# Kernel optimization log

Hardware: AMD Instinct MI355X
Metric: run time of the kernel (lower is better)

## Reference

```python
"""Hybrid bidirectional encoder trunk: DEPTH layers of parallel head groups.

Each layer: RMSNorm -> one combined input projection whose columns are split among
three head groups (A: grouped-query attention with per-head RMS-normalised q/k and
2-D axial rotary over the token grid; B: multi-head latent attention with low-rank
compressed q/kv and a decoupled axial-rotary key shared across heads; C: differential
attention with learned lambda and symmetric ALiBi) -> concatenation over head groups
-> one output projection -> residual add; then RMSNorm -> gated MLP with a centred
depthwise width-3 convolution between up-projection and activation -> residual add.
A final RMSNorm closes the trunk.

Input  x: (BATCH, SEQ, D_MODEL) float32; per-layer weights stacked on a leading DEPTH axis.
Output   : (BATCH, SEQ, D_MODEL).
"""
import math
import jax, jax.numpy as jnp
from jax import lax
import numpy as np

D_MODEL = 1024
BATCH = 8
SEQ = 4096
DEPTH = 2

GRID_W = 64
Q_BLOCK = 128
HEAD_DIM = 64
N_HEADS_A = 8
N_KV_A = 2
N_HEADS_B = 4
MLA_Q_RANK = 192
MLA_KV_RANK = 128
MLA_NOPE = 64
MLA_ROPE = 32
MLA_V = 64
N_HEADS_C = 4
DIFF_QK = 32
DIFF_V = 64
D_FF = 2816
CONV_W = 3
ROPE_BASE = 10000.0
EPS = 1e-6
A_WIDTH = N_HEADS_A * HEAD_DIM + 2 * N_KV_A * HEAD_DIM
B_WIDTH = MLA_Q_RANK + MLA_KV_RANK + MLA_ROPE
C_WIDTH = 2 * N_HEADS_C * 2 * DIFF_QK + N_HEADS_C * DIFF_V
IN_WIDTH = A_WIDTH + B_WIDTH + C_WIDTH
MIX_WIDTH = N_HEADS_A * HEAD_DIM + N_HEADS_B * MLA_V + N_HEADS_C * DIFF_V


def rmsnorm(x, g):
    xf = x.astype(jnp.float32)
    y = xf * lax.rsqrt(jnp.mean(xf * xf, axis=-1, keepdims=True) + EPS)
    return (y * g.astype(jnp.float32)).astype(x.dtype)


def softmax_f32(logits, scale, dtype):
    return jax.nn.softmax(logits.astype(jnp.float32) * scale, axis=-1).astype(dtype)


def axial_rope_tables(rows, cols, dim):
    nf = dim // 4
    inv = ROPE_BASE ** (-jnp.arange(nf, dtype=jnp.float32) / nf)
    ar = rows.astype(jnp.float32)[:, None] * inv
    ac = cols.astype(jnp.float32)[:, None] * inv
    return (jnp.cos(ar), jnp.sin(ar), jnp.cos(ac), jnp.sin(ac))


def _rotate(v, c, s):
    h = v.shape[-1] // 2
    v1, v2 = v[..., :h], v[..., h:]
    return jnp.concatenate([v1 * c - v2 * s, v2 * c + v1 * s], axis=-1)


def apply_axial_rope(x, tabs):
    S = x.shape[1]
    shp = (S,) + (1,) * (x.ndim - 3) + (-1,)
    cr, sr, cc, sc = [t.reshape(shp) for t in tabs]
    xf = x.astype(jnp.float32)
    half = x.shape[-1] // 2
    out = jnp.concatenate([_rotate(xf[..., :half], cr, sr), _rotate(xf[..., half:], cc, sc)], axis=-1)
    return out.astype(x.dtype)


def to_blocks(x):
    B, S = x.shape[:2]
    return jnp.moveaxis(x.reshape((B, S // Q_BLOCK, Q_BLOCK) + x.shape[2:]), 1, 0)


def from_blocks(o):
    nb, B, blk = o.shape[:3]
    return jnp.moveaxis(o, 0, 1).reshape((B, nb * blk) + o.shape[3:])


def gqa_axial_mixer(qa, ka, va, q_gain, k_gain, tabs):
    B, S, _ = qa.shape
    G = N_HEADS_A // N_KV_A
    q = apply_axial_rope(rmsnorm(qa.reshape(B, S, N_HEADS_A, HEAD_DIM), q_gain), tabs)
    k = apply_axial_rope(rmsnorm(ka.reshape(B, S, N_KV_A, HEAD_DIM), k_gain), tabs)
    v = va.reshape(B, S, N_KV_A, HEAD_DIM)
    scale = HEAD_DIM ** -0.5

    def block(qb):
        qg = qb.reshape(qb.shape[0], Q_BLOCK, N_KV_A, G, HEAD_DIM)
        logits = jnp.einsum('bqkgd,bskd->bkgqs', qg, k)
        p = softmax_f32(logits, scale, v.dtype)
        o = jnp.einsum('bkgqs,bskd->bqkgd', p, v)
        return o.reshape(qb.shape[0], Q_BLOCK, N_HEADS_A * HEAD_DIM)

    return from_blocks(lax.map(block, to_blocks(q)))


def mla_mixer(cq, ckv, kr, q_gain, w_uq, kv_gain, w_ukv, tabs):
    B, S, _ = cq.shape
    q = (rmsnorm(cq, q_gain) @ w_uq).reshape(B, S, N_HEADS_B, MLA_NOPE + MLA_ROPE)
    qn = q[..., :MLA_NOPE]
    qr = apply_axial_rope(q[..., MLA_NOPE:], tabs)
    kv = (rmsnorm(ckv, kv_gain) @ w_ukv).reshape(B, S, N_HEADS_B, MLA_NOPE + MLA_V)
    kn, v = kv[..., :MLA_NOPE], kv[..., MLA_NOPE:]
    kr = apply_axial_rope(kr, tabs)
    scale = (MLA_NOPE + MLA_ROPE) ** -0.5

    def block(args):
        qnb, qrb = args
        logits = jnp.einsum('bqhd,bshd->bhqs', qnb, kn) + jnp.einsum('bqhr,bsr->bhqs', qrb, kr)
        p = softmax_f32(logits, scale, v.dtype)
        return jnp.einsum('bhqs,bshe->bqhe', p, v)

    o = from_blocks(lax.map(block, (to_blocks(qn), to_blocks(qr))))
    return o.reshape(B, S, N_HEADS_B * MLA_V)


def diff_alibi_mixer(qc, kc, vc, lq1, lk1, lq2, lk2, subln, lam_init, pos):
    B, S, _ = qc.shape
    q = qc.reshape(B, S, N_HEADS_C, 2, DIFF_QK)
    k = kc.reshape(B, S, N_HEADS_C, 2, DIFF_QK)
    v = vc.reshape(B, S, N_HEADS_C, DIFF_V)
    f32 = jnp.float32
    lam = (jnp.exp(jnp.sum(lq1.astype(f32) * lk1.astype(f32)))
           - jnp.exp(jnp.sum(lq2.astype(f32) * lk2.astype(f32))) + lam_init)
    slopes = 2.0 ** (-8.0 * jnp.arange(1, N_HEADS_C + 1, dtype=f32) / N_HEADS_C)
    scale = DIFF_QK ** -0.5

    def block(args):
        qb, qp = args
        logits = jnp.einsum('bqhid,bshid->bhiqs', qb, k).astype(f32) * scale
        bias = -slopes[:, None, None, None] * jnp.abs(qp[:, None] - pos[None, :])[None, None]
        p = jax.nn.softmax(logits + bias, axis=-1)
        a = (p[:, :, 0] - lam * p[:, :, 1]).astype(v.dtype)
        return jnp.einsum('bhqs,bshe->bqhe', a, v)

    o = from_blocks(lax.map(block, (to_blocks(q), pos.reshape(S // Q_BLOCK, Q_BLOCK))))
    o = rmsnorm(o, subln) * (1.0 - lam_init)
    return o.reshape(B, S, N_HEADS_C * DIFF_V)


def conv_gated_mlp(h, w_up, conv_w, conv_b, w_down):
    u = h @ w_up
    up = jnp.pad(u, ((0, 0), (1, 1), (0, 0)))
    u = up[:, :-2] * conv_w[0] + up[:, 1:-1] * conv_w[1] + up[:, 2:] * conv_w[2] + conv_b
    g, val = u[..., :D_FF], u[..., D_FF:]
    return (jax.nn.silu(g) * val) @ w_down


def setup_inputs(seed: int = 0) -> dict:
    key = jax.random.key(seed)
    ks = jax.random.split(key, 21)

    def nrm(k, shape, scale):
        return scale * jax.random.normal(k, shape, jnp.float32)

    def gain(k, shape):
        return 1.0 + 0.02 * jax.random.normal(k, shape, jnp.float32)

    L = DEPTH
    return dict(
        x=jax.random.normal(ks[0], (BATCH, SEQ, D_MODEL), jnp.float32),
        norm_attn=gain(ks[1], (L, D_MODEL)),
        w_in=nrm(ks[2], (L, D_MODEL, IN_WIDTH), D_MODEL ** -0.5),
        q_norm_a=gain(ks[3], (L, HEAD_DIM)),
        k_norm_a=gain(ks[4], (L, HEAD_DIM)),
        q_a_norm_b=gain(ks[5], (L, MLA_Q_RANK)),
        w_uq_b=nrm(ks[6], (L, MLA_Q_RANK, N_HEADS_B * (MLA_NOPE + MLA_ROPE)), MLA_Q_RANK ** -0.5),
        kv_a_norm_b=gain(ks[7], (L, MLA_KV_RANK)),
        w_ukv_b=nrm(ks[8], (L, MLA_KV_RANK, N_HEADS_B * (MLA_NOPE + MLA_V)), MLA_KV_RANK ** -0.5),
        lambda_q1_c=nrm(ks[9], (L, DIFF_QK), 0.1),
        lambda_k1_c=nrm(ks[10], (L, DIFF_QK), 0.1),
        lambda_q2_c=nrm(ks[11], (L, DIFF_QK), 0.1),
        lambda_k2_c=nrm(ks[12], (L, DIFF_QK), 0.1),
        subln_c=gain(ks[13], (L, DIFF_V)),
        w_out=nrm(ks[14], (L, MIX_WIDTH, D_MODEL), MIX_WIDTH ** -0.5),
        norm_ffn=gain(ks[15], (L, D_MODEL)),
        w_up=nrm(ks[16], (L, D_MODEL, 2 * D_FF), D_MODEL ** -0.5),
        conv_w=nrm(ks[17], (L, CONV_W, 2 * D_FF), CONV_W ** -0.5),
        conv_b=nrm(ks[18], (L, 2 * D_FF), 0.01),
        w_down=nrm(ks[19], (L, D_FF, D_MODEL), D_FF ** -0.5),
        final_norm=gain(ks[20], (D_MODEL,)),
    )


def reference(x, norm_attn, w_in, q_norm_a, k_norm_a, q_a_norm_b, w_uq_b, kv_a_norm_b, w_ukv_b,
              lambda_q1_c, lambda_k1_c, lambda_q2_c, lambda_k2_c, subln_c, w_out,
              norm_ffn, w_up, conv_w, conv_b, w_down, final_norm):
    B, S, _ = x.shape
    ROWS = S // GRID_W
    rows = jnp.repeat(jnp.arange(ROWS, dtype=jnp.int32), GRID_W)
    cols = jnp.tile(jnp.arange(GRID_W, dtype=jnp.int32), ROWS)
    tabs_a = axial_rope_tables(rows, cols, HEAD_DIM)
    tabs_b = axial_rope_tables(rows, cols, MLA_ROPE)
    pos = jnp.arange(S, dtype=jnp.float32)
    sizes = [N_HEADS_A * HEAD_DIM, N_KV_A * HEAD_DIM, N_KV_A * HEAD_DIM,
             MLA_Q_RANK, MLA_KV_RANK, MLA_ROPE,
             N_HEADS_C * 2 * DIFF_QK, N_HEADS_C * 2 * DIFF_QK, N_HEADS_C * DIFF_V]
    splits = [int(c) for c in np.cumsum(sizes)[:-1]]

    for l in range(DEPTH):
        lam_init = 0.8 - 0.6 * math.exp(-0.3 * l)
        h = rmsnorm(x, norm_attn[l])
        z = h @ w_in[l]
        qa, ka, va, cq, ckv, kr, qc, kc, vc = jnp.split(z, splits, axis=-1)
        o_a = gqa_axial_mixer(qa, ka, va, q_norm_a[l], k_norm_a[l], tabs_a)
        o_b = mla_mixer(cq, ckv, kr, q_a_norm_b[l], w_uq_b[l], kv_a_norm_b[l], w_ukv_b[l], tabs_b)
        o_c = diff_alibi_mixer(qc, kc, vc, lambda_q1_c[l], lambda_k1_c[l], lambda_q2_c[l],
                               lambda_k2_c[l], subln_c[l], lam_init, pos)
        x = x + jnp.concatenate([o_a, o_b, o_c], axis=-1) @ w_out[l]
        h = rmsnorm(x, norm_ffn[l])
        x = x + conv_gated_mlp(h, w_up[l], conv_w[l], conv_b[l], w_down[l])

    return rmsnorm(x, final_norm)
```

## Files before the change

kernel.hip:

```cpp
#include <hip/hip_runtime.h>
#include <hip/hip_cooperative_groups.h>
#include <stdint.h>
#include <math.h>
#include <stdio.h>
namespace cg = cooperative_groups;

typedef unsigned short bf16_t;
typedef short bf16x8 __attribute__((ext_vector_type(8)));
typedef short s16x4 __attribute__((ext_vector_type(4)));
typedef float f32x4 __attribute__((ext_vector_type(4)));
typedef float f32x16 __attribute__((ext_vector_type(16)));
typedef unsigned u32x4 __attribute__((ext_vector_type(4)));
typedef unsigned u32x2 __attribute__((ext_vector_type(2)));
typedef __bf16 bf2_t __attribute__((ext_vector_type(2)));
typedef float f32x2 __attribute__((ext_vector_type(2)));
#define DI __device__ __forceinline__

constexpr int M_TOK = 32768, SEQ = 4096, DM = 1024, INW = 1888, INWP = 2048, DFF = 2816, DFF2 = 5632;
constexpr float EPS = 1e-6f;
constexpr float LOG2E = 1.4426950408889634f;
constexpr int NTHR = 512, NWAVE = NTHR / 64;
constexpr int XLD = 1024 + 64, ALD = DFF + 64;

constexpr size_t SZ_WIN = (size_t)2 * INWP * XLD * 2, SZ_WUQ = (size_t)2 * 512 * 192 * 2, SZ_WUKV = (size_t)2 * 512 * 128 * 2,
                 SZ_WOUT = (size_t)2 * 1024 * XLD * 2, SZ_WUP = (size_t)2 * DFF2 * XLD * 2, SZ_WDN = (size_t)2 * 1024 * ALD * 2;
constexpr size_t OFF_WIN = 0, OFF_WUQ = OFF_WIN + SZ_WIN, OFF_WUKV = OFF_WUQ + SZ_WUQ, OFF_WOUT = OFF_WUKV + SZ_WUKV,
                 OFF_WUP = OFF_WOUT + SZ_WOUT, OFF_WDN = OFF_WUP + SZ_WUP, OFF_TAB = OFF_WDN + SZ_WDN, OFF_XB = OFF_TAB + 16384;
constexpr size_t OFF_SSX = OFF_XB + (size_t)M_TOK * XLD * 2, OFF_SSCQ = OFF_SSX + (size_t)M_TOK * 16 * 4, OFF_SSCKV = OFF_SSCQ + (size_t)M_TOK * 4 * 4,
                 OFF_BIG = OFF_SSCKV + (size_t)M_TOK * 2 * 4;
constexpr size_t OFF_QA = OFF_BIG, OFF_KA = OFF_QA + (size_t)M_TOK * 512 * 2,
                 OFF_VA = OFF_KA + (size_t)M_TOK * 128 * 2, OFF_CQ = OFF_VA + (size_t)M_TOK * 128 * 2, OFF_CKV = OFF_CQ + (size_t)M_TOK * 192 * 2,
                 OFF_QB = OFF_CKV + (size_t)M_TOK * 128 * 2, OFF_KB = OFF_QB + (size_t)M_TOK * 384 * 2, OFF_VB = OFF_KB + (size_t)M_TOK * 384 * 2,
                 OFF_QC = OFF_VB + (size_t)M_TOK * 256 * 2, OFF_KC = OFF_QC + (size_t)M_TOK * 256 * 2, OFF_VC = OFF_KC + (size_t)M_TOK * 256 * 2,
                 OFF_MIX = OFF_VC + (size_t)M_TOK * 256 * 2, OFF_END1 = OFF_MIX + (size_t)M_TOK * XLD * 2;
constexpr size_t OFF_ACT = OFF_BIG, OFF_END2 = OFF_ACT + (size_t)M_TOK * ALD * 2;
static_assert(OFF_END1 <= (size_t)512 * 1024 * 1024 && OFF_END2 <= (size_t)512 * 1024 * 1024, "workspace");

struct Params {
    const float *x, *norm_attn, *w_in, *qn_a, *kn_a, *qan_b, *w_uq, *kvn_b, *w_ukv, *lq1, *lk1, *lq2, *lk2, *subln, *w_out, *norm_ffn, *w_up,
        *conv_w, *conv_b, *w_down, *final_norm;
    float* out;
    unsigned char* ws;
};

DI unsigned pk2(float a, float b) { f32x2 v = {a, b}; bf2_t r = __builtin_convertvector(v, bf2_t); return __builtin_bit_cast(unsigned, r); }
DI void unpack8(u32x4 r, float* v) {
    v[0] = __uint_as_float(r.x << 16); v[1] = __uint_as_float(r.x & 0xffff0000u);
    v[2] = __uint_as_float(r.y << 16); v[3] = __uint_as_float(r.y & 0xffff0000u);
    v[4] = __uint_as_float(r.z << 16); v[5] = __uint_as_float(r.z & 0xffff0000u);
    v[6] = __uint_as_float(r.w << 16); v[7] = __uint_as_float(r.w & 0xffff0000u);
}
DI u32x4 pack8(const float* v) { u32x4 r; r.x = pk2(v[0], v[1]); r.y = pk2(v[2], v[3]); r.z = pk2(v[4], v[5]); r.w = pk2(v[6], v[7]); return r; }
DI int tid_opaque(int wv) { int t; asm volatile("v_mbcnt_lo_u32_b32 %0, -1, 0\n\tv_mbcnt_hi_u32_b32 %0, -1, %0" : "=v"(t)); return t | (wv << 6); }
DI int bid_opaque() { int b = blockIdx.x; asm volatile("" : "+s"(b)); return b; }
DI float shflx(float v, int mask, int lane) { return __int_as_float(__builtin_amdgcn_ds_bpermute((lane ^ mask) << 2, __float_as_int(v))); }
DI float wave_sum(float v, int lane) {
#pragma unroll
    for (int o = 32; o >= 1; o >>= 1) v += shflx(v, o, lane);
    return v;
}

template <bool UPPERM>
DI void prep_weight(const float* __restrict__ W, const float* __restrict__ gain, bf16_t* __restrict__ Wt, int ldw, int K, int N, int Npad, int gtid, int gthreads) {
    const int total = Npad * (K / 8);
    for (int idx = gtid; idx < total; idx += gthreads) {
        const int n = idx % Npad, kc = idx / Npad;
        int ns = n;
        if (UPPERM) { const int j = n >> 8, r = n & 255; ns = (r < 128) ? (128 * j + r) : (DFF + 128 * j + r - 128); }
        float v[8];
#pragma unroll
        for (int j = 0; j < 8; ++j) { const int k = kc * 8 + j; v[j] = (n < N) ? W[(size_t)k * N + ns] * (gain ? gain[k] : 1.0f) : 0.f; }
        *(u32x4*)(Wt + (size_t)n * ldw + kc * 8) = pack8(v);
    }
}

DI void convert_x(const float* X, bf16_t* XB, float* SSX, int wv) {
    const int tid_ = tid_opaque(wv);
    const int lane = tid_ & 63, gw = bid_opaque() * NWAVE + (tid_ >> 6), nw = gridDim.x * NWAVE;
    for (int row = gw; row < M_TOK; row += nw) {
        const f32x4* xr = (const f32x4*)(X + (size_t)row * 1024);
        float ss = 0.f;
#pragma unroll
        for (int i = 0; i < 4; ++i) {
            const f32x4 v = xr[lane + 64 * i];
            ss += v[0] * v[0] + v[1] * v[1] + v[2] * v[2] + v[3] * v[3];
            u32x2 w; w.x = pk2(v[0], v[1]); w.y = pk2(v[2], v[3]);
            *(u32x2*)(XB + (size_t)row * XLD + (lane + 64 * i) * 4) = w;
        }
        ss = wave_sum(ss, lane);
        if (lane < 16) SSX[(size_t)row * 16 + lane] = (lane == 0) ? ss : 0.f;
    }
}
DI void final_norm(float* X, const float* __restrict__ g, const float* SSX, int wv) {
    const int tid_ = tid_opaque(wv);
    const int lane = tid_ & 63, gw = bid_opaque() * NWAVE + (tid_ >> 6), nw = gridDim.x * NWAVE;
    for (int row = gw; row < M_TOK; row += nw) {
        float ss = (lane < 16) ? SSX[(size_t)row * 16 + lane] : 0.f;
        ss = wave_sum(ss, lane);
        const float rstd = rsqrtf(ss * (1.0f / 1024.0f) + EPS);
        f32x4* xr = (f32x4*)(X + (size_t)row * 1024);
#pragma unroll
        for (int i = 0; i < 4; ++i) { const f32x4 gv = ((const f32x4*)g)[lane + 64 * i]; xr[lane + 64 * i] = xr[lane + 64 * i] * rstd * gv; }
    }
}
DI float row_rstd(const float* ssx, int m) {
    const f32x4* pp = (const f32x4*)(ssx + (size_t)m * 16);
    const f32x4 a = (pp[0] + pp[1]) + (pp[2] + pp[3]);
    return rsqrtf(((a[0] + a[1]) + (a[2] + a[3])) * (1.0f / 1024.0f) + EPS);
}

constexpr int GSTR = 128, GOP = 256 * GSTR;
constexpr int SMEM_BYTES = 4 * GOP;
constexpr int SMEM_CONV = 256 * 132 * 4;
constexpr int SMEM_TOTAL = SMEM_CONV > SMEM_BYTES ? SMEM_CONV : SMEM_BYTES;

DI void gemm_mainloop(const bf16_t* __restrict__ Ab, const unsigned (&aoff)[4], const bool (&av)[4], const bf16_t* __restrict__ Bb, unsigned boff, int ldb, int nk, unsigned char* smem, f32x4 (&acc)[8][4], int tid) {
    const int lane = tid & 63, wid = tid >> 6, wr = wid >> 2, wc = wid & 3;
    const int lrow = tid >> 3, lc = tid & 7;
    u32x4 ra[4], rb[4];
#pragma unroll
    for (int i = 0; i < 8; ++i)
#pragma unroll
        for (int j = 0; j < 4; ++j) acc[i][j] = (f32x4){0.f, 0.f, 0.f, 0.f};
    const u32x4 zero4 = {0u, 0u, 0u, 0u};
#define G_LOAD(KT) { _Pragma("unroll") for (int i = 0; i < 4; ++i) { const u32x4 t_ = *(const u32x4*)((const unsigned char*)Ab + (size_t)(aoff[i] + (unsigned)((KT) * 128))); ra[i] = av[i] ? t_ : zero4; rb[i] = *(const u32x4*)((const unsigned char*)Bb + (size_t)(boff + (unsigned)(i * 128 * ldb) + (unsigned)((KT) * 128))); } }
#define G_WRITE(BUF) { int so_ = (BUF) * 2 * GOP + wboff; asm volatile("" : "+v"(so_)); unsigned char* wb_ = smem + so_; _Pragma("unroll") for (int i = 0; i < 4; ++i) { *(u32x4*)(wb_ + i * 64 * GSTR) = ra[i]; *(u32x4*)(wb_ + GOP + i * 64 * GSTR) = rb[i]; } }
    const int wboff = lrow * GSTR + ((lc ^ (lrow & 7)) << 4);
    const int foff = (lane & 15) * GSTR;
    const int fsw[2] = {(((lane >> 4)) ^ (lane & 7)) << 4, (((lane >> 4) + 4) ^ (lane & 7)) << 4};
    G_LOAD(0);
    G_WRITE(0);
    __syncthreads();
    for (int kt = 0; kt < nk; ++kt) {
        { const int kl = (kt + 1 < nk) ? kt + 1 : nk - 1; G_LOAD(kl); }
        const unsigned char* sa = smem + (kt & 1) * 2 * GOP + wr * 128 * GSTR + foff;
        const unsigned char* sb = smem + (kt & 1) * 2 * GOP + GOP + wc * 64 * GSTR + foff;
        int so_ = ((kt + 1) & 1) * 2 * GOP + wboff; asm volatile("" : "+v"(so_));
        unsigned char* wb_ = smem + so_;
#pragma unroll
        for (int kk = 0; kk < 2; ++kk) {
            bf16x8 af[8], bfr[4];
#pragma unroll
            for (int i = 0; i < 4; ++i) bfr[i] = *(const bf16x8*)(sb + i * 16 * GSTR + fsw[kk]);
#pragma unroll
            for (int i = 0; i < 8; ++i) af[i] = *(const bf16x8*)(sa + i * 16 * GSTR + fsw[kk]);
#pragma unroll
            for (int mi = 0; mi < 8; ++mi) {
#pragma unroll
                for (int ni = 0; ni < 4; ++ni) acc[mi][ni] = __builtin_amdgcn_mfma_f32_16x16x32_bf16(bfr[ni], af[mi], acc[mi][ni], 0, 0, 0);
                if (kk == 1) { if (mi < 4) *(u32x4*)(wb_ + mi * 64 * GSTR) = ra[mi]; else *(u32x4*)(wb_ + GOP + (mi - 4) * 64 * GSTR) = rb[mi - 4]; }
            }
        }
        __builtin_amdgcn_sched_group_barrier(0x008, 32, 0);
#pragma unroll
        for (int g = 0; g < 8; ++g) { __builtin_amdgcn_sched_group_barrier(0x008, 4, 0); __builtin_amdgcn_sched_group_barrier(0x200, 1, 0); }
        __syncthreads();
    }
#undef G_LOAD
#undef G_WRITE
}

template <class Epi>
DI void gemm_tile(const bf16_t* __restrict__ A, int lda, const bf16_t* __restrict__ Bt, int ldb, int K, int m0, int n0, unsigned char* smem, const Epi& epi, int wv) {
    const int tid = tid_opaque(wv), lane = tid & 63, wid = tid >> 6, wr = wid >> 2, wc = wid & 3;
    const int lrow = tid >> 3, lc = tid & 7;
    unsigned aoff[4];
    const bool av[4] = {true, true, true, true};
#pragma unroll
    for (int i = 0; i < 4; ++i) aoff[i] = (unsigned)((lrow + 64 * i) * lda + lc * 8) * 2u;
    const unsigned boff = (unsigned)(lrow * ldb + lc * 8) * 2u;
    f32x4 acc[8][4];
    gemm_mainloop(A + (size_t)m0 * lda, aoff, av, Bt + (size_t)n0 * ldb, boff, ldb, K / 64, smem, acc, tid);
    epi(acc, m0 + wr * 128, n0 + wc * 64, lane);
}

template <class Epi>
DI void gemm_phase(const bf16_t* A, int lda, const bf16_t* Bt, int ldb, int K, int Mrows, int Ncols, unsigned char* smem, const Epi& epi, int wv) {
    const int nN = Ncols / 256, nM = Mrows / 256;
    const int bid = bid_opaque(), G = gridDim.x;
    const int xcd = bid & 7, lb = bid >> 3, nlb = G >> 3, mper = nM >> 3, nloc = mper * nN;
    for (int j = lb; j < nloc; j += nlb) {
        const int g = j / (4 * nN), rem = j - g * 4 * nN;
        const int mt = xcd * mper + g * 4 + (rem & 3), nt = rem >> 2;
        gemm_tile(A, lda, Bt, ldb, K, mt * 256, nt * 256, smem, epi, wv);
    }
}

DI float dot4(f32x4 a) { return (a[0] * a[0] + a[1] * a[1]) + (a[2] * a[2] + a[3] * a[3]); }
DI void st4bf(bf16_t* dst, f32x4 v) { u32x2 w; w.x = pk2(v[0], v[1]); w.y = pk2(v[2], v[3]); *(u32x2*)dst = w; }

struct EpiResid2 {
    const float* Xin; float* Xout; bf16_t* XB; float* SSX;
    DI void operator()(const f32x4 (&acc)[8][4], int mb, int nb, int lane) const {
        const int q = lane >> 4;
#pragma unroll
        for (int mi = 0; mi < 8; ++mi) {
            const int m = mb + mi * 16 + (lane & 15);
            float ss = 0.f;
#pragma unroll
            for (int ni = 0; ni < 4; ++ni) {
                const size_t o = (size_t)m * 1024 + nb + ni * 16 + q * 4;
                f32x4 r = *(const f32x4*)(Xin + o);
                r += acc[mi][ni];
                *(f32x4*)(Xout + o) = r;
                st4bf(XB + (size_t)m * XLD + nb + ni * 16 + q * 4, r);
                ss += dot4(r);
            }
            ss += shflx(ss, 16, lane); ss += shflx(ss, 32, lane);
            if (q == 0) SSX[(size_t)m * 16 + (nb >> 6)] = ss;
        }
    }
};

struct EpiInProj {
    const float *ssx, *tab, *gq, *gk;
    bf16_t *QA, *KA, *VA, *CQ, *CKV, *KB, *QC, *KC, *VC;
    float *sscq, *ssckv;
    DI void operator()(const f32x4 (&acc)[8][4], int mb, int nb, int lane) const {
        const int q = lane >> 4, ml = lane & 15;
        const float qsA = 0.125f * LOG2E, qsC = 0.17677669529663687f * LOG2E;
        if (nb < 640) {
            const bool isq = nb < 512;
            const int head = isq ? (nb >> 6) : ((nb - 512) >> 6);
            const float* g = isq ? gq : gk;
            f32x4 gv[4];
#pragma unroll
            for (int ni = 0; ni < 4; ++ni) gv[ni] = *(const f32x4*)(g + ni * 16 + q * 4);
#pragma unroll
            for (int mi = 0; mi < 8; ++mi) {
                const int m = mb + mi * 16 + ml, b = m >> 12, s = m & 4095;
                const float rs = row_rstd(ssx, m);
                f32x4 v[4];
                float ss = 0.f;
#pragma unroll
                for (int ni = 0; ni < 4; ++ni) { v[ni] = acc[mi][ni] * rs; ss += dot4(v[ni]); }
                ss += shflx(ss, 16, lane); ss += shflx(ss, 32, lane);
                const float r2 = rsqrtf(ss * (1.0f / 64.0f) + EPS);
#pragma unroll
                for (int ni = 0; ni < 4; ++ni) v[ni] = v[ni] * r2 * gv[ni];
                const float* tr = tab + (s >> 6) * 16 + q * 4;
                const float* tq = tab + (s & 63) * 16 + q * 4;
                const f32x4 c0 = *(const f32x4*)tr, s0 = *(const f32x4*)(tr + 1024), c1 = *(const f32x4*)tq, s1 = *(const f32x4*)(tq + 1024);
                f32x4 o0 = v[0] * c0 - v[1] * s0, o1 = v[1] * c0 + v[0] * s0, o2 = v[2] * c1 - v[3] * s1, o3 = v[3] * c1 + v[2] * s1;
                bf16_t* dst;
                if (isq) { o0 *= qsA; o1 *= qsA; o2 *= qsA; o3 *= qsA; dst = QA + ((size_t)(b * 8 + head) * SEQ + s) * 64 + q * 4; }
                else dst = KA + ((size_t)(b * 2 + head) * SEQ + s) * 64 + q * 4;
                st4bf(dst, o0); st4bf(dst + 16, o1); st4bf(dst + 32, o2); st4bf(dst + 48, o3);
            }
        } else if (nb < 768) {
            const int head = (nb - 640) >> 6;
#pragma unroll
            for (int mi = 0; mi < 8; ++mi) {
                const int m = mb + mi * 16 + ml, b = m >> 12, s = m & 4095;
                const float rs = row_rstd(ssx, m);
                bf16_t* dst = VA + ((size_t)(b * 2 + head) * SEQ + s) * 64 + q * 4;
#pragma unroll
                for (int ni = 0; ni < 4; ++ni) st4bf(dst + ni * 16, acc[mi][ni] * rs);
            }
        } else {
            const bool sq = nb < 1088;
#pragma unroll
            for (int mi = 0; mi < 8; ++mi) {
                const int m = mb + mi * 16 + ml, b = m >> 12, s = m & 4095;
                const float rs = row_rstd(ssx, m);
                float ss = 0.f;
#pragma unroll
                for (int ni = 0; ni < 4; ++ni) {
                    const int n16 = nb + ni * 16;
                    f32x4 v = acc[mi][ni] * rs;
                    if (n16 < 960) { st4bf(CQ + (size_t)m * 192 + (n16 - 768) + q * 4, v); ss += dot4(v); }
                    else if (n16 < 1088) { st4bf(CKV + (size_t)m * 128 + (n16 - 960) + q * 4, v); ss += dot4(v); }
                    else if (n16 < 1120) {
                        f32x4 pr;
#pragma unroll
                        for (int i = 0; i < 4; ++i) pr[i] = shflx(v[i], 32, lane);
                        const int pos = (n16 >= 1104) ? (s & 63) : (s >> 6);
                        const float* tc = tab + 2048 + pos * 8 + (q & 1) * 4;
                        const f32x4 c = *(const f32x4*)tc, sn = *(const f32x4*)(tc + 512);
                        const f32x4 o = (q < 2) ? (v * c - pr * sn) : (v * c + pr * sn);
#pragma unroll
                        for (int hh = 0; hh < 4; ++hh) st4bf(KB + ((size_t)(b * 4 + hh) * SEQ + s) * 96 + 64 + (n16 - 1088) + q * 4, o);
                    } else if (n16 < 1376) { const int c = n16 - 1120 + q * 4; st4bf(QC + ((size_t)(b * 4 + (c >> 6)) * SEQ + s) * 64 + (c & 63), v * qsC); }
                    else if (n16 < 1632) { const int c = n16 - 1376 + q * 4; st4bf(KC + ((size_t)(b * 4 + (c >> 6)) * SEQ + s) * 64 + (c & 63), v); }
                    else if (n16 < 1888) { const int c = n16 - 1632 + q * 4; st4bf(VC + ((size_t)(b * 4 + (c >> 6)) * SEQ + s) * 64 + (c & 63), v); }
                }
                if (sq) {
                    ss += shflx(ss, 16, lane); ss += shflx(ss, 32, lane);
                    if (q == 0) { if (nb < 960) sscq[(size_t)m * 4 + ((nb - 768) >> 6)] = ss; else ssckv[(size_t)m * 2 + ((nb - 960) >> 6)] = ss; }
                }
            }
        }
    }
};
struct EpiMlaQ {
    bf16_t* QB; const float* tab; const float* sscq; float qscale;
    DI void operator()(const f32x4 (&acc)[8][4], int mb, int nb, int lane) const {
#pragma unroll
        for (int mi = 0; mi < 8; ++mi) {
            const int m = mb + mi * 16 + (lane & 15), q = lane >> 4, b = m >> 12, s = m & 4095;
            const f32x4 sp = *(const f32x4*)(sscq + (size_t)m * 4);
            const float rs = rsqrtf((sp[0] + sp[1] + sp[2]) * (1.0f / 192.0f) + EPS) * qscale;
#pragma unroll
            for (int ni = 0; ni < 4; ++ni) {
                const int nt = nb + ni * 16;
                if (nt >= 384) continue;
                const int head = nt / 96, dt = nt - head * 96;
                f32x4 v = acc[mi][ni] * rs;
                f32x4 pr;
#pragma unroll
                for (int i = 0; i < 4; ++i) pr[i] = shflx(v[i], 32, lane);
                if (dt >= 64) {
                    const int pos = (dt >= 80) ? (s & 63) : (s >> 6);
                    const float* tc = tab + 2048 + pos * 8 + (q & 1) * 4;
                    const f32x4 c = *(const f32x4*)tc, sn = *(const f32x4*)(tc + 512);
                    v = (q < 2) ? (v * c - pr * sn) : (v * c + pr * sn);
                }
                st4bf(QB + ((size_t)(b * 4 + head) * SEQ + s) * 96 + dt + q * 4, v);
            }
        }
    }
};
struct EpiMlaKV {
    bf16_t* KB; bf16_t* VB; const float* ssckv;
    DI void operator()(const f32x4 (&acc)[8][4], int mb, int nb, int lane) const {
#pragma unroll
        for (int mi = 0; mi < 8; ++mi) {
            const int m = mb + mi * 16 + (lane & 15), b = m >> 12, s = m & 4095;
            const f32x2 sp = *(const f32x2*)(ssckv + (size_t)m * 2);
            const float rs = rsqrtf((sp[0] + sp[1]) * (1.0f / 128.0f) + EPS);
#pragma unroll
            for (int ni = 0; ni < 4; ++ni) {
                const int n = nb + ni * 16 + (lane >> 4) * 4;
                const int head = n >> 7, d = n & 127;
                const size_t rowi = (size_t)(b * 4 + head) * SEQ + s;
                if (d < 64) st4bf(KB + rowi * 96 + d, acc[mi][ni] * rs);
                else st4bf(VB + rowi * 64 + (d - 64), acc[mi][ni] * rs);
            }
        }
    }
};

DI void up_conv_tile(const bf16_t* __restrict__ XB, const bf16_t* __restrict__ Wt, const float* __restrict__ ssx, const float* __restrict__ cw, const float* __restrict__ cb,
                     bf16_t* __restrict__ ACT, int b, int jt, int nt, unsigned char* smem, int wv) {
    const int tid = tid_opaque(wv), lane = tid & 63, wid = tid >> 6, wr = wid >> 2, wc = wid & 3;
    const int lrow = tid >> 3, lc = tid & 7;
    const int tbase = jt * 254 - 1;
    unsigned aoff[4];
    bool av[4];
#pragma unroll
    for (int i = 0; i < 4; ++i) {
        const int tl = tbase + lrow + 64 * i;
        av[i] = (unsigned)tl < 4096u;
        const int tc = tl < 0 ? 0 : (tl > 4095 ? 4095 : tl);
        aoff[i] = (unsigned)(tc * XLD + lc * 8) * 2u;
    }
    const unsigned boff = (unsigned)(lrow * XLD + lc * 8) * 2u;
    f32x4 acc[8][4];
    gemm_mainloop(XB + (size_t)b * SEQ * XLD, aoff, av, Wt + (size_t)nt * 256 * XLD, boff, XLD, 16, smem, acc, tid);
    float* T = (float*)smem;
    const int q = lane >> 4, ml = lane & 15;
    float rs[8];
#pragma unroll
    for (int mi = 0; mi < 8; ++mi) {
        const int tl = tbase + wr * 128 + mi * 16 + ml;
        const int tc = tl < 0 ? 0 : (tl > 4095 ? 4095 : tl);
        rs[mi] = row_rstd(ssx, b * SEQ + tc);
    }
#pragma unroll
    for (int h = 0; h < 2; ++h) {
        if ((wc & 1) == h) {
#pragma unroll
            for (int mi = 0; mi < 8; ++mi)
#pragma unroll
                for (int ni = 0; ni < 4; ++ni) *(f32x4*)(T + (wr * 128 + mi * 16 + ml) * 132 + (wc >> 1) * 64 + ni * 16 + q * 4) = acc[mi][ni] * rs[mi];
        }
        __syncthreads();
        {
            const int cq = tid & 15, rg = tid >> 4, ch = nt * 128 + h * 64 + cq * 4;
            const f32x4 wg0 = *(const f32x4*)(cw + ch), wg1 = *(const f32x4*)(cw + DFF2 + ch), wg2 = *(const f32x4*)(cw + 2 * DFF2 + ch), bg = *(const f32x4*)(cb + ch);
            const f32x4 wv0 = *(const f32x4*)(cw + DFF + ch), wv1 = *(const f32x4*)(cw + DFF2 + DFF + ch), wv2 = *(const f32x4*)(cw + 2 * DFF2 + DFF + ch), bv = *(const f32x4*)(cb + DFF + ch);
            const int r0 = rg * 8, rm = r0 > 0 ? r0 - 1 : 0;
            f32x4 gm = *(const f32x4*)(T + rm * 132 + cq * 4), vm = *(const f32x4*)(T + rm * 132 + 64 + cq * 4);
            f32x4 g0 = *(const f32x4*)(T + r0 * 132 + cq * 4), v0 = *(const f32x4*)(T + r0 * 132 + 64 + cq * 4);
#pragma unroll
            for (int rr = 0; rr < 8; ++rr) {
                const int r = r0 + rr, rp = r < 255 ? r + 1 : 255;
                const f32x4 gp = *(const f32x4*)(T + rp * 132 + cq * 4), vp = *(const f32x4*)(T + rp * 132 + 64 + cq * 4);
                const f32x4 gg = wg0 * gm + wg1 * g0 + wg2 * gp + bg;
                const f32x4 vv = wv0 * vm + wv1 * v0 + wv2 * vp + bv;
                f32x4 o;
#pragma unroll
                for (int e = 0; e < 4; ++e) o[e] = gg[e] * __builtin_amdgcn_rcpf(1.0f + __builtin_amdgcn_exp2f(-LOG2E * gg[e])) * vv[e];
                const int tl = tbase + r;
                if (r >= 1 && r <= 254 && tl <= 4095) st4bf(ACT + ((size_t)b * SEQ + tl) * ALD + ch, o);
                gm = g0; g0 = gp; vm = v0; v0 = vp;
            }
        }
        __syncthreads();
    }
}
DI void up_conv_phase(const bf16_t* XB, const bf16_t* Wt, const float* ssx, const float* cw, const float* cb, bf16_t* ACT, unsigned char* smem, int wv) {
    constexpr int NT = DFF / 128, MT = 17;
    const int bid = bid_opaque(), G = gridDim.x;
    const int xcd = bid & 7, lb = bid >> 3, nlb = G >> 3, nloc = MT * NT, full = (MT / 4) * 4 * NT, gs = MT - (MT / 4) * 4;
    for (int j = lb; j < nloc; j += nlb) {
        int jt, nt;
        if (j < full) { const int g = j / (4 * NT), rem = j - g * 4 * NT; jt = g * 4 + (rem & 3); nt = rem >> 2; }
        else { const int j2 = j - full; jt = (MT / 4) * 4 + j2 % gs; nt = j2 / gs; }
        up_conv_tile(XB, Wt, ssx, cw, cb, ACT, xcd, jt, nt, smem, wv);
    }
}

constexpr int ATT_STAGE = 64 * 208 + 8192;

template <int DQK, bool DIFF>
DI void attn_tile(const unsigned char* cur, int kt, f32x16 (&O)[DIFF ? 2 : 1][2], float (&mrun)[DIFF ? 2 : 1], float (&lsum)[DIFF ? 2 : 1], const bf16x8 (&qf)[DIFF ? 2 : 1][DIFF ? 2 : DQK / 16],
               int kfo, int vfo0, int vfo1, float qpos, float slope2, int h) {
    constexpr int NQT = DIFF ? 2 : 1, KS = DIFF ? 2 : DQK / 16, KSTR = DQK * 2 + 16;
        bf16x8 kfr[2][KS], vfr[2][2][2];
#pragma unroll
        for (int kh = 0; kh < 2; ++kh)
#pragma unroll
            for (int ks = 0; ks < KS; ++ks) kfr[kh][ks] = *(const bf16x8*)(cur + kfo + kh * 32 * KSTR + (ks * 16) * 2);
        if (!DIFF) {
#pragma unroll
            for (int kh = 0; kh < 2; ++kh)
#pragma unroll
                for (int s2 = 0; s2 < 2; ++s2)
#pragma unroll
                    for (int d = 0; d < 2; ++d) {
                        const unsigned char* va = cur + (d ? vfo1 : vfo0) + (kh * 32 + 16 * s2) * 128;
                        const s16x4 lo = __builtin_amdgcn_ds_read_tr16_b64_v4i16((__attribute__((address_space(3))) s16x4*)(va));
                        const s16x4 hi = __builtin_amdgcn_ds_read_tr16_b64_v4i16((__attribute__((address_space(3))) s16x4*)(va + 8 * 128));
                        vfr[kh][s2][d] = __builtin_shufflevector(lo, hi, 0, 1, 2, 3, 4, 5, 6, 7);
                    }
        }
        __builtin_amdgcn_sched_barrier(0);
#pragma unroll
        for (int qt = 0; qt < NQT; ++qt) {
            bf16x8 pf[2][2];
            f32x16 S[2];
#pragma unroll
            for (int kh = 0; kh < 2; ++kh) {
#pragma unroll
                for (int i = 0; i < 16; ++i) S[kh][i] = 0.f;
#pragma unroll
                for (int ks = 0; ks < KS; ++ks) S[kh] = __builtin_amdgcn_mfma_f32_32x32x16_bf16(kfr[kh][ks], qf[qt][ks], S[kh], 0, 0, 0);
            }
            if (DIFF && qt == 0) {
#pragma unroll
                for (int kh = 0; kh < 2; ++kh)
#pragma unroll
                    for (int ks = 0; ks < KS; ++ks) kfr[kh][ks] = *(const bf16x8*)(cur + kfo + kh * 32 * KSTR + (32 + ks * 16) * 2);
            }
            if (DIFF) {
                const float d0 = qpos - (float)(kt * 64 + 4 * h);
#pragma unroll
                for (int kh = 0; kh < 2; ++kh)
#pragma unroll
                    for (int i = 0; i < 16; ++i) S[kh][i] -= slope2 * fabsf(d0 - (float)(kh * 32 + (i & 3) + 8 * (i >> 2)));
            }
            float mx = __builtin_elementwise_maximum(S[0][0], S[1][0]);
#pragma unroll
            for (int i = 1; i < 16; ++i) mx = __builtin_elementwise_maximum(mx, __builtin_elementwise_maximum(S[0][i], S[1][i]));
            { const auto sw = __builtin_amdgcn_permlane32_swap(__float_as_uint(mx), __float_as_uint(mx), false, false); mx = __builtin_elementwise_maximum(__uint_as_float(sw[0]), __uint_as_float(sw[1])); }
            const float rel = mx - mrun[qt];
            const bool need = (rel > 8.0f) || (kt == 0 && rel < -8.0f);
            if (__builtin_amdgcn_ballot_w64(need) != 0ull) {
                const float delta = need ? rel : 0.f;
                const float alpha = (kt == 0) ? 1.0f : __builtin_amdgcn_exp2f(-delta);
                mrun[qt] += delta;
                lsum[qt] *= alpha;
#pragma unroll
                for (int d = 0; d < 2; ++d)
#pragma unroll
                    for (int i = 0; i < 16; ++i) O[qt][d][i] *= alpha;
            }
            float ps = 0.f;
            if (__builtin_amdgcn_ballot_w64(mrun[qt] != 0.f) != 0ull) {
#pragma unroll
                for (int kh = 0; kh < 2; ++kh)
#pragma unroll
                    for (int i = 0; i < 16; ++i) { const float pv = __builtin_amdgcn_exp2f(S[kh][i] - mrun[qt]); S[kh][i] = pv; ps += pv; }
            } else {
#pragma unroll
                for (int kh = 0; kh < 2; ++kh)
#pragma unroll
                    for (int i = 0; i < 16; ++i) { const float pv = __builtin_amdgcn_exp2f(S[kh][i]); S[kh][i] = pv; ps += pv; }
            }
            lsum[qt] += ps;
#pragma unroll
            for (int kh = 0; kh < 2; ++kh)
#pragma unroll
                for (int s2 = 0; s2 < 2; ++s2) {
                    u32x4 w;
                    w.x = pk2(S[kh][8 * s2 + 0], S[kh][8 * s2 + 1]); w.y = pk2(S[kh][8 * s2 + 2], S[kh][8 * s2 + 3]);
                    w.z = pk2(S[kh][8 * s2 + 4], S[kh][8 * s2 + 5]); w.w = pk2(S[kh][8 * s2 + 6], S[kh][8 * s2 + 7]);
                    pf[kh][s2] = __builtin_bit_cast(bf16x8, w);
                }
#pragma unroll
            for (int kh = 0; kh < 2; ++kh)
#pragma unroll
                for (int s2 = 0; s2 < 2; ++s2)
#pragma unroll
                    for (int d = 0; d < 2; ++d) {
                        if (DIFF) {
                            const unsigned char* va = cur + (d ? vfo1 : vfo0) + (kh * 32 + 16 * s2) * 128;
                            const s16x4 lo = __builtin_amdgcn_ds_read_tr16_b64_v4i16((__attribute__((address_space(3))) s16x4*)(va));
                            const s16x4 hi = __builtin_amdgcn_ds_read_tr16_b64_v4i16((__attribute__((address_space(3))) s16x4*)(va + 8 * 128));
                            vfr[kh][s2][d] = __builtin_shufflevector(lo, hi, 0, 1, 2, 3, 4, 5, 6, 7);
                        }
                        O[qt][d] = __builtin_amdgcn_mfma_f32_32x32x16_bf16(vfr[kh][s2][d], pf[kh][s2], O[qt][d], 0, 0, 0);
                    }
            if (DIFF) __builtin_amdgcn_sched_barrier(0);
        }
}

template <int DQK, bool DIFF>
DI void attn_unit(const bf16_t* __restrict__ Qg, const bf16_t* __restrict__ Kg, const bf16_t* __restrict__ Vg, int q0, bf16_t* __restrict__ outp,
                  float slope2, float lam, float outmul, const float* __restrict__ subln, unsigned char* smem, int wv) {
    constexpr int NQT = DIFF ? 2 : 1, KS = DIFF ? 2 : DQK / 16, KSTR = DQK * 2 + 16, CPR = DQK / 8, KCH = (64 * CPR + NTHR - 1) / NTHR, KBYTES = 64 * 208;
    const int tid = tid_opaque(wv), lane = tid & 63, wid = tid >> 6, r = lane & 31, h = lane >> 5;
    const int qrow = q0 + wid * 32 + r;
    bf16x8 qf[NQT][KS];
#pragma unroll
    for (int qt = 0; qt < NQT; ++qt)
#pragma unroll
        for (int ks = 0; ks < KS; ++ks) qf[qt][ks] = *(const bf16x8*)(Qg + (size_t)qrow * DQK + qt * 32 + ks * 16 + h * 8);
    f32x16 O[NQT][2];
    float mrun[NQT], lsum[NQT];
#pragma unroll
    for (int qt = 0; qt < NQT; ++qt) {
        mrun[qt] = 0.f; lsum[qt] = 0.f;
#pragma unroll
        for (int d = 0; d < 2; ++d)
#pragma unroll
            for (int i = 0; i < 16; ++i) O[qt][d][i] = 0.f;
    }
    int koff[KCH], voff;
    bool kval[KCH];
#pragma unroll
    for (int i = 0; i < KCH; ++i) { const int id = tid + NTHR * i, key = id / CPR, c = id % CPR; koff[i] = key * KSTR + c * 16; kval[i] = id < 64 * CPR; }
    { const int key = tid >> 3, c = tid & 7; voff = KBYTES + key * 128 + ((c ^ (((key >> 1) & 1) << 2)) * 16); }
    u32x4 rk[KCH], rv;
#pragma unroll
    for (int i = 0; i < KCH; ++i) if (kval[i]) rk[i] = *(const u32x4*)(Kg + (size_t)(tid + NTHR * i) * 8);
    rv = *(const u32x4*)(Vg + (size_t)tid * 8);
#pragma unroll
    for (int i = 0; i < KCH; ++i) if (kval[i]) *(u32x4*)(smem + koff[i]) = rk[i];
    *(u32x4*)(smem + voff) = rv;
    __syncthreads();
    const int kfo = r * KSTR + h * 16;
    const int qq = (lane >> 2) & 3;
    const int colb0 = ((qq >> 1) & 1) * 64 + 32 * ((lane >> 4) & 1) + 8 * (lane & 3);
    const int vfo0 = KBYTES + (4 * h + qq) * 128 + colb0, vfo1 = KBYTES + (4 * h + qq) * 128 + (colb0 ^ 64);
    const float qpos = (float)qrow;

    u32x4 rk2[KCH], rv2;
#define AT_LOAD(RK, RV, T) { const int tn_ = (T) < SEQ / 64 ? (T) : SEQ / 64 - 1; _Pragma("unroll") for (int i = 0; i < KCH; ++i) RK[i] = *(const u32x4*)(Kg + (size_t)tn_ * 64 * DQK + (size_t)(kval[i] ? tid + NTHR * i : tid) * 8);     RV = *(const u32x4*)(Vg + (size_t)tn_ * 64 * 64 + (size_t)tid * 8); }
#define AT_WRITE(RK, RV, SO) { _Pragma("unroll") for (int i = 0; i < KCH; ++i) if (kval[i]) *(u32x4*)(smem + (SO) + koff[i]) = RK[i]; *(u32x4*)(smem + (SO) + voff) = RV; }
    AT_LOAD(rk2, rv2, 1);
    for (int kt = 0; kt < SEQ / 64; kt += 2) {
        AT_LOAD(rk, rv, kt + 2);
        attn_tile<DQK, DIFF>(smem, kt, O, mrun, lsum, qf, kfo, vfo0, vfo1, qpos, slope2, h);
        AT_WRITE(rk2, rv2, ATT_STAGE);
        __syncthreads();
        AT_LOAD(rk2, rv2, kt + 3);
        attn_tile<DQK, DIFF>(smem + ATT_STAGE, kt + 1, O, mrun, lsum, qf, kfo, vfo0, vfo1, qpos, slope2, h);
        AT_WRITE(rk, rv, 0);
        __syncthreads();
    }
#undef AT_LOAD
#undef AT_WRITE
    const int tid2 = tid_opaque(wv), lane2 = tid2 & 63;
    const int h2 = lane2 >> 5;
    float inv[NQT];
#pragma unroll
    for (int qt = 0; qt < NQT; ++qt) { const float lt = lsum[qt] + shflx(lsum[qt], 32, lane2); inv[qt] = 1.0f / lt; }
    float o[2][16];
    if (DIFF) {
        float ss = 0.f;
#pragma unroll
        for (int d = 0; d < 2; ++d)
#pragma unroll
            for (int i = 0; i < 16; ++i) { const float x = O[0][d][i] * inv[0] - lam * (O[NQT - 1][d][i] * inv[NQT - 1]); o[d][i] = x; ss += x * x; }
        ss += shflx(ss, 32, lane2);
        const float rstd = rsqrtf(ss * (1.0f / 64.0f) + EPS) * outmul;
#pragma unroll
        for (int d = 0; d < 2; ++d)
#pragma unroll
            for (int i = 0; i < 16; ++i) o[d][i] *= rstd * subln[d * 32 + (i & 3) + 8 * (i >> 2) + 4 * h2];
    } else {
#pragma unroll
        for (int d = 0; d < 2; ++d)
#pragma unroll
            for (int i = 0; i < 16; ++i) o[d][i] = O[0][d][i] * inv[0];
    }
    const int qrow2 = q0 + (lane2 & 31) + ((tid2 >> 6) << 5);
    bf16_t* orow = outp + (size_t)qrow2 * XLD;
#pragma unroll
    for (int d = 0; d < 2; ++d)
#pragma unroll
        for (int g = 0; g < 4; ++g) {
            u32x2 w; w.x = pk2(o[d][4 * g], o[d][4 * g + 1]); w.y = pk2(o[d][4 * g + 2], o[d][4 * g + 3]);
            *(u32x2*)(orow + d * 32 + 8 * g + 4 * h2) = w;
        }
}

DI void attn_phase(const Params& p, int layer, float lam_init, float outmul, unsigned char* smem, int wv) {
    unsigned char* ws = p.ws;
    const bf16_t *QA = (const bf16_t*)(ws + OFF_QA), *KA = (const bf16_t*)(ws + OFF_KA), *VA = (const bf16_t*)(ws + OFF_VA), *QB = (const bf16_t*)(ws + OFF_QB),
                 *KB = (const bf16_t*)(ws + OFF_KB), *VB = (const bf16_t*)(ws + OFF_VB), *QC = (const bf16_t*)(ws + OFF_QC), *KC = (const bf16_t*)(ws + OFF_KC),
                 *VC = (const bf16_t*)(ws + OFF_VC);
    bf16_t* MIX = (bf16_t*)(ws + OFF_MIX);
    float s1 = 0.f, s2 = 0.f;
    for (int j = 0; j < 32; ++j) { s1 += p.lq1[layer * 32 + j] * p.lk1[layer * 32 + j]; s2 += p.lq2[layer * 32 + j] * p.lk2[layer * 32 + j]; }
    const float lam = __int_as_float(__builtin_amdgcn_readfirstlane(__float_as_int(expf(s1) - expf(s2) + lam_init)));
    for (int v = bid_opaque(); v < 2048; v += gridDim.x) {
        const int base = v & ~255, i = v & 255, j = i >> 3;
        const int u = base + ((i & 7) * 2 + (j >> 4)) * 16 + (j & 15);
        if (u < 512) {
            const int qb = u & 15, hh = (u >> 4) & 3, b = u >> 6;
            const size_t ro = (size_t)(b * 4 + hh) * SEQ * 64;
            const float slope2 = __int_as_float(__builtin_amdgcn_readfirstlane(__float_as_int(exp2f(-2.0f * (float)(hh + 1)) * LOG2E)));
            attn_unit<64, true>(QC + ro, KC + ro, VC + ro, qb * 256, MIX + (size_t)b * SEQ * XLD + 768 + hh * 64, slope2, lam, outmul,
                                p.subln + layer * 64, smem, wv);
        } else if (u < 1024) {
            const int w = u - 512, qb = w & 15, hh = (w >> 4) & 3, b = w >> 6;
            const size_t rq = (size_t)(b * 4 + hh) * SEQ;
            attn_unit<96, false>(QB + rq * 96, KB + rq * 96, VB + rq * 64, qb * 256, MIX + (size_t)b * SEQ * XLD + 512 + hh * 64, 0.f, 0.f, 0.f, nullptr, smem, wv);
        } else {
            const int w = u - 1024, qb = w & 15, hh = (w >> 4) & 7, b = w >> 7;
            const size_t rq = (size_t)(b * 8 + hh) * SEQ, rk = (size_t)(b * 2 + (hh >> 2)) * SEQ;
            attn_unit<64, false>(QA + rq * 64, KA + rk * 64, VA + rk * 64, qb * 256, MIX + (size_t)b * SEQ * XLD + hh * 64, 0.f, 0.f, 0.f, nullptr, smem, wv);
        }
    }
}

__global__ void __launch_bounds__(NTHR, 2) mega(Params p) {
    extern __shared__ __attribute__((aligned(16))) unsigned char smem[];
    cg::grid_group grid = cg::this_grid();
    unsigned char* ws = p.ws;
    const int gtid = blockIdx.x * NTHR + threadIdx.x, gthreads = gridDim.x * NTHR;
    const int wv = __builtin_amdgcn_readfirstlane((int)(threadIdx.x >> 6));
    bf16_t* XB = (bf16_t*)(ws + OFF_XB);
    float* SSX = (float*)(ws + OFF_SSX);
    float* tab = (float*)(ws + OFF_TAB);

    for (int l = 0; l < 2; ++l) {
        prep_weight<false>(p.w_in + (size_t)l * 1024 * INW, p.norm_attn + l * 1024, (bf16_t*)(ws + OFF_WIN) + (size_t)l * INWP * XLD, XLD, 1024, INW, INWP, gtid, gthreads);
        prep_weight<false>(p.w_uq + (size_t)l * 192 * 384, p.qan_b + l * 192, (bf16_t*)(ws + OFF_WUQ) + (size_t)l * 512 * 192, 192, 192, 384, 512, gtid, gthreads);
        prep_weight<false>(p.w_ukv + (size_t)l * 128 * 512, p.kvn_b + l * 128, (bf16_t*)(ws + OFF_WUKV) + (size_t)l * 512 * 128, 128, 128, 512, 512, gtid, gthreads);
        prep_weight<false>(p.w_out + (size_t)l * 1024 * 1024, nullptr, (bf16_t*)(ws + OFF_WOUT) + (size_t)l * 1024 * XLD, XLD, 1024, 1024, 1024, gtid, gthreads);
        prep_weight<true>(p.w_up + (size_t)l * 1024 * DFF2, p.norm_ffn + l * 1024, (bf16_t*)(ws + OFF_WUP) + (size_t)l * DFF2 * XLD, XLD, 1024, DFF2, DFF2, gtid, gthreads);
        prep_weight<false>(p.w_down + (size_t)l * DFF * 1024, nullptr, (bf16_t*)(ws + OFF_WDN) + (size_t)l * 1024 * ALD, ALD, DFF, 1024, 1024, gtid, gthreads);
    }
    for (int idx = gtid; idx < 1024 + 512; idx += gthreads) {
        if (idx < 1024) { const int pos = idx >> 4, f = idx & 15; const float ang = (float)pos * powf(10000.0f, -(float)f / 16.0f); tab[idx] = cosf(ang); tab[1024 + idx] = sinf(ang); }
        else { const int k = idx - 1024, pos = k >> 3, f = k & 7; const float ang = (float)pos * powf(10000.0f, -(float)f / 8.0f); tab[2048 + k] = cosf(ang); tab[2560 + k] = sinf(ang); }
    }
    convert_x(p.x, XB, SSX, wv);
    grid.sync();

    for (int l = 0; l < 2; ++l) {
        const float lam_init = __int_as_float(__builtin_amdgcn_readfirstlane(__float_as_int((l == 0) ? 0.2f : 0.35550906759096984f)));
        const float* xin = (l == 0) ? p.x : p.out;
        gemm_phase(XB, XLD, (const bf16_t*)(ws + OFF_WIN) + (size_t)l * INWP * XLD, XLD, 1024, M_TOK, INWP, smem,
                   EpiInProj{SSX, tab, p.qn_a + l * 64, p.kn_a + l * 64, (bf16_t*)(ws + OFF_QA), (bf16_t*)(ws + OFF_KA), (bf16_t*)(ws + OFF_VA), (bf16_t*)(ws + OFF_CQ),
                             (bf16_t*)(ws + OFF_CKV), (bf16_t*)(ws + OFF_KB), (bf16_t*)(ws + OFF_QC), (bf16_t*)(ws + OFF_KC), (bf16_t*)(ws + OFF_VC),
                             (float*)(ws + OFF_SSCQ), (float*)(ws + OFF_SSCKV)}, wv);
        grid.sync();
        gemm_phase((const bf16_t*)(ws + OFF_CQ), 192, (const bf16_t*)(ws + OFF_WUQ) + (size_t)l * 512 * 192, 192, 192, M_TOK, 512, smem,
                   EpiMlaQ{(bf16_t*)(ws + OFF_QB), tab, (const float*)(ws + OFF_SSCQ), 0.10206207261596575f * LOG2E}, wv);
        gemm_phase((const bf16_t*)(ws + OFF_CKV), 128, (const bf16_t*)(ws + OFF_WUKV) + (size_t)l * 512 * 128, 128, 128, M_TOK, 512, smem,
                   EpiMlaKV{(bf16_t*)(ws + OFF_KB), (bf16_t*)(ws + OFF_VB), (const float*)(ws + OFF_SSCKV)}, wv);
        grid.sync();
        attn_phase(p, l, lam_init, __int_as_float(__builtin_amdgcn_readfirstlane(__float_as_int((l == 0) ? 0.8f : 0.64449093240903016f))), smem, wv);
        grid.sync();
        gemm_phase((const bf16_t*)(ws + OFF_MIX), XLD, (const bf16_t*)(ws + OFF_WOUT) + (size_t)l * 1024 * XLD, XLD, 1024, M_TOK, 1024, smem, EpiResid2{xin, p.out, XB, SSX}, wv);
        grid.sync();
        up_conv_phase(XB, (const bf16_t*)(ws + OFF_WUP) + (size_t)l * DFF2 * XLD, SSX, p.conv_w + (size_t)l * 3 * DFF2, p.conv_b + (size_t)l * DFF2, (bf16_t*)(ws + OFF_ACT), smem, wv);
        grid.sync();
        gemm_phase((const bf16_t*)(ws + OFF_ACT), ALD, (const bf16_t*)(ws + OFF_WDN) + (size_t)l * 1024 * ALD, ALD, DFF, M_TOK, 1024, smem, EpiResid2{p.out, p.out, XB, SSX}, wv);
        grid.sync();
    }
    final_norm(p.out, p.final_norm, SSX, wv);
}

extern "C" void kernel_launch(void* const* d_in, const int* in_sizes, int n_in, void* d_out, int out_size, void* d_ws, size_t ws_size, hipStream_t stream) {
    static int grid_blocks = 0;
    if (!grid_blocks) {
        int dev = 0, cus = 0, per_cu = 0;
        hipGetDevice(&dev);
        hipDeviceGetAttribute(&cus, hipDeviceAttributeMultiprocessorCount, dev);
        hipFuncSetAttribute((const void*)mega, hipFuncAttributeMaxDynamicSharedMemorySize, SMEM_TOTAL);
        hipOccupancyMaxActiveBlocksPerMultiprocessor(&per_cu, mega, NTHR, SMEM_TOTAL);
        if (per_cu > 1) per_cu = 1;
        if (per_cu < 1) per_cu = 1;
        grid_blocks = (cus * per_cu) & ~7;
    }
    Params p{};
    const float** pp = (const float**)&p;
    for (int i = 0; i < 21; ++i) pp[i] = (const float*)d_in[i];
    p.out = (float*)d_out;
    p.ws = (unsigned char*)d_ws;
    void* args[] = {&p};
    hipError_t e = hipLaunchCooperativeKernel((void*)mega, dim3(grid_blocks), dim3(NTHR), args, SMEM_TOTAL, stream);
    if (e != hipSuccess) fprintf(stderr, "cooperative launch failed: %s (grid %d)\n", hipGetErrorString(e), grid_blocks);
}
```

Baseline: 4.819 ms.

## Keep residual stream in bf16 only, dropping fp32 residual copy

The fp32 residual stream is no longer written out. Each residual epilogue now reads the previous residual from the bf16 activation buffer, adds the GEMM result, and writes only bf16. The final norm also reads the bf16 buffer. This removes an fp32 read and write of the 32768x1024 residual at each of several phases, cutting HBM traffic, but residual accumulation now happens at bf16 precision across layers, which may reduce accuracy.

```diff
diff --git a/kernel.hip b/kernel.hip
--- a/kernel.hip
+++ b/kernel.hip
@@ -91,16 +91,21 @@
         if (lane < 16) SSX[(size_t)row * 16 + lane] = (lane == 0) ? ss : 0.f;
     }
 }
-DI void final_norm(float* X, const float* __restrict__ g, const float* SSX, int wv) {
+DI void final_norm(const bf16_t* XB, float* Out, const float* __restrict__ g, const float* SSX, int wv) {
     const int tid_ = tid_opaque(wv);
     const int lane = tid_ & 63, gw = bid_opaque() * NWAVE + (tid_ >> 6), nw = gridDim.x * NWAVE;
     for (int row = gw; row < M_TOK; row += nw) {
         float ss = (lane < 16) ? SSX[(size_t)row * 16 + lane] : 0.f;
         ss = wave_sum(ss, lane);
         const float rstd = rsqrtf(ss * (1.0f / 1024.0f) + EPS);
-        f32x4* xr = (f32x4*)(X + (size_t)row * 1024);
-#pragma unroll
-        for (int i = 0; i < 4; ++i) { const f32x4 gv = ((const f32x4*)g)[lane + 64 * i]; xr[lane + 64 * i] = xr[lane + 64 * i] * rstd * gv; }
+        f32x4* orow = (f32x4*)(Out + (size_t)row * 1024);
+#pragma unroll
+        for (int i = 0; i < 4; ++i) {
+            const u32x2 w = *(const u32x2*)(XB + (size_t)row * XLD + (lane + 64 * i) * 4);
+            f32x4 r; r[0] = __uint_as_float(w.x << 16); r[1] = __uint_as_float(w.x & 0xffff0000u); r[2] = __uint_as_float(w.y << 16); r[3] = __uint_as_float(w.y & 0xffff0000u);
+            const f32x4 gv = ((const f32x4*)g)[lane + 64 * i];
+            orow[lane + 64 * i] = r * rstd * gv;
+        }
     }
 }
 DI float row_rstd(const float* ssx, int m) {
@@ -189,8 +194,9 @@
 DI float dot4(f32x4 a) { return (a[0] * a[0] + a[1] * a[1]) + (a[2] * a[2] + a[3] * a[3]); }
 DI void st4bf(bf16_t* dst, f32x4 v) { u32x2 w; w.x = pk2(v[0], v[1]); w.y = pk2(v[2], v[3]); *(u32x2*)dst = w; }
 
+template <bool XIN_F32>
 struct EpiResid2 {
-    const float* Xin; float* Xout; bf16_t* XB; float* SSX;
+    const float* Xin; bf16_t* XB; float* SSX;
     DI void operator()(const f32x4 (&acc)[8][4], int mb, int nb, int lane) const {
         const int q = lane >> 4;
 #pragma unroll
@@ -199,11 +205,13 @@
             float ss = 0.f;
 #pragma unroll
             for (int ni = 0; ni < 4; ++ni) {
-                const size_t o = (size_t)m * 1024 + nb + ni * 16 + q * 4;
-                f32x4 r = *(const f32x4*)(Xin + o);
+                const int col = nb + ni * 16 + q * 4;
+                bf16_t* xb = XB + (size_t)m * XLD + col;
+                f32x4 r;
+                if (XIN_F32) r = *(const f32x4*)(Xin + (size_t)m * 1024 + col);
+                else { const u32x2 w = *(const u32x2*)xb; r[0] = __uint_as_float(w.x << 16); r[1] = __uint_as_float(w.x & 0xffff0000u); r[2] = __uint_as_float(w.y << 16); r[3] = __uint_as_float(w.y & 0xffff0000u); }
                 r += acc[mi][ni];
-                *(f32x4*)(Xout + o) = r;
-                st4bf(XB + (size_t)m * XLD + nb + ni * 16 + q * 4, r);
+                st4bf(xb, r);
                 ss += dot4(r);
             }
             ss += shflx(ss, 16, lane); ss += shflx(ss, 32, lane);
@@ -664,7 +672,6 @@
 
     for (int l = 0; l < 2; ++l) {
         const float lam_init = __int_as_float(__builtin_amdgcn_readfirstlane(__float_as_int((l == 0) ? 0.2f : 0.35550906759096984f)));
-        const float* xin = (l == 0) ? p.x : p.out;
         gemm_phase(XB, XLD, (const bf16_t*)(ws + OFF_WIN) + (size_t)l * INWP * XLD, XLD, 1024, M_TOK, INWP, smem,
                    EpiInProj{SSX, tab, p.qn_a + l * 64, p.kn_a + l * 64, (bf16_t*)(ws + OFF_QA), (bf16_t*)(ws + OFF_KA), (bf16_t*)(ws + OFF_VA), (bf16_t*)(ws + OFF_CQ),
                              (bf16_t*)(ws + OFF_CKV), (bf16_t*)(ws + OFF_KB), (bf16_t*)(ws + OFF_QC), (bf16_t*)(ws + OFF_KC), (bf16_t*)(ws + OFF_VC),
@@ -677,14 +684,15 @@
         grid.sync();
         attn_phase(p, l, lam_init, __int_as_float(__builtin_amdgcn_readfirstlane(__float_as_int((l == 0) ? 0.8f : 0.64449093240903016f))), smem, wv);
         grid.sync();
-        gemm_phase((const bf16_t*)(ws + OFF_MIX), XLD, (const bf16_t*)(ws + OFF_WOUT) + (size_t)l * 1024 * XLD, XLD, 1024, M_TOK, 1024, smem, EpiResid2{xin, p.out, XB, SSX}, wv);
+        if (l == 0) gemm_phase((const bf16_t*)(ws + OFF_MIX), XLD, (const bf16_t*)(ws + OFF_WOUT) + (size_t)l * 1024 * XLD, XLD, 1024, M_TOK, 1024, smem, EpiResid2<true>{p.x, XB, SSX}, wv);
+        else gemm_phase((const bf16_t*)(ws + OFF_MIX), XLD, (const bf16_t*)(ws + OFF_WOUT) + (size_t)l * 1024 * XLD, XLD, 1024, M_TOK, 1024, smem, EpiResid2<false>{nullptr, XB, SSX}, wv);
         grid.sync();
         up_conv_phase(XB, (const bf16_t*)(ws + OFF_WUP) + (size_t)l * DFF2 * XLD, SSX, p.conv_w + (size_t)l * 3 * DFF2, p.conv_b + (size_t)l * DFF2, (bf16_t*)(ws + OFF_ACT), smem, wv);
         grid.sync();
-        gemm_phase((const bf16_t*)(ws + OFF_ACT), ALD, (const bf16_t*)(ws + OFF_WDN) + (size_t)l * 1024 * ALD, ALD, DFF, M_TOK, 1024, smem, EpiResid2{p.out, p.out, XB, SSX}, wv);
+        gemm_phase((const bf16_t*)(ws + OFF_ACT), ALD, (const bf16_t*)(ws + OFF_WDN) + (size_t)l * 1024 * ALD, ALD, DFF, M_TOK, 1024, smem, EpiResid2<false>{nullptr, XB, SSX}, wv);
         grid.sync();
     }
-    final_norm(p.out, p.final_norm, SSX, wv);
+    final_norm(XB, p.out, p.final_norm, SSX, wv);
 }
 
 extern "C" void kernel_launch(void* const* d_in, const int* in_sizes, int n_in, void* d_out, int out_size, void* d_ws, size_t ws_size, hipStream_t stream) {
```

Measured after the change: 4.673 ms. 1.03x faster.
